# Kernel tuning notes

Hardware: AMD Instinct MI355X
Metric: run time of the kernel (lower is better)

## Reference

```python
import jax
import jax.numpy as jnp
from jax import lax

D_MODEL = 2048
BATCH = 16
SEQ = 256
DEPTH = 2
DEC_BATCH = 8
DEC_SEQ = 1024
PAST_LEN = 512

GRID_W = 64
N_BRANCH = 4
BRANCH_W = D_MODEL // N_BRANCH
NA_HEAD_DIM = 64
NA_HEADS = BRANCH_W // NA_HEAD_DIM
NA_WIN_ROWS = 8
NA_WIN_COLS = 16
RPB_ROWS = 2 * NA_WIN_ROWS - 1
RPB_COLS = 2 * NA_WIN_COLS - 1
ROPE_BASE = 10000.0
ATTN_BLOCK = 128
GMLP_CHUNK = 128
GMLP_GROUPS = 4
GMLP_GROUP_CH = BRANCH_W // GMLP_GROUPS
FNET_GROUPS = 4
FNET_GROUP_CH = BRANCH_W // FNET_GROUPS
POOL_WINDOWS = (2, 4, 8, 16)
POOL_GROUP_CH = BRANCH_W // len(POOL_WINDOWS)
MIX_WIDTH = N_BRANCH * BRANCH_W
D_FF = 4 * D_MODEL
EPS = 1e-6
NEG_INF = -1e30
IN_COLS = 7 * BRANCH_W + N_BRANCH * D_MODEL
SPLIT_POINTS = tuple(BRANCH_W * i for i in range(1, 8))


def rmsnorm(x, g):
    xf = x.astype(jnp.float32)
    y = xf * lax.rsqrt(jnp.mean(xf * xf, axis=-1, keepdims=True) + EPS)
    return (y * g.astype(jnp.float32)).astype(x.dtype)


def axial_angles(n):
    t = jnp.arange(n)
    pos = jnp.stack([t // GRID_W, t % GRID_W], axis=-1).astype(jnp.float32)
    half = NA_HEAD_DIM // 2
    inv = 1.0 / (ROPE_BASE ** (jnp.arange(0, half, 2, dtype=jnp.float32) / half))
    return pos[:, :, None] * inv


def apply_axial_rope(x, ang):
    B, N, H, Dh = x.shape
    xs = x.astype(jnp.float32).reshape(B, N, H, 2, 2, Dh // 4)
    cos = jnp.cos(ang)[None, :, None]
    sin = jnp.sin(ang)[None, :, None]
    x1 = xs[..., 0, :]
    x2 = xs[..., 1, :]
    out = jnp.stack([x1 * cos - x2 * sin, x1 * sin + x2 * cos], axis=-2)
    return out.reshape(x.shape).astype(x.dtype)


def context_attention(q, k, v):
    B, S, H, Dh = q.shape
    nb = S // ATTN_BLOCK
    scale = Dh ** -0.5
    kt = k.transpose(0, 2, 1, 3)
    vt = v.transpose(0, 2, 1, 3)
    qb = q.reshape(B, nb, ATTN_BLOCK, H, Dh).transpose(1, 0, 2, 3, 4)

    def block(qi):
        s = jnp.einsum('bqhd,bhkd->bhqk', qi, kt).astype(jnp.float32) * scale
        p = jax.nn.softmax(s, axis=-1).astype(vt.dtype)
        return jnp.einsum('bhqk,bhkd->bqhd', p, vt)

    o = lax.map(block, qb)
    return o.transpose(1, 0, 2, 3, 4).reshape(B, S, H * Dh), kt, vt


def latent_neighbourhood_attention(q, k, v, k_ctx, v_ctx, rpb):
    B, N, H, Dh = q.shape
    rows = N // GRID_W
    wr = min(NA_WIN_ROWS, rows)
    scale = Dh ** -0.5
    ang = axial_angles(N)
    qr = apply_axial_rope(q, ang).reshape(B, rows, GRID_W, H, Dh)
    kr = apply_axial_rope(k, ang).reshape(B, rows, GRID_W, H, Dh)
    qp = q.reshape(B, rows, GRID_W, H, Dh)
    vg = v.reshape(B, rows, GRID_W, H, Dh)
    cq = jnp.arange(GRID_W)
    cs = jnp.clip(cq - NA_WIN_COLS // 2, 0, GRID_W - NA_WIN_COLS)
    kc = jnp.arange(GRID_W)
    col_ok = (kc[None, :] >= cs[:, None]) & (kc[None, :] < cs[:, None] + NA_WIN_COLS)
    col_mask = jnp.where(col_ok, 0.0, NEG_INF).astype(jnp.float32)
    dc_idx = jnp.clip(kc[None, :] - cq[:, None], -(NA_WIN_COLS - 1), NA_WIN_COLS - 1) + NA_WIN_COLS - 1
    rpb_c = rpb[:, :, dc_idx]

    def row_block(r):
        rs = jnp.clip(r - NA_WIN_ROWS // 2, 0, rows - wr)
        q_r = lax.dynamic_index_in_dim(qr, r, axis=1, keepdims=False)
        qp_r = lax.dynamic_index_in_dim(qp, r, axis=1, keepdims=False)
        k_b = lax.dynamic_slice_in_dim(kr, rs, wr, axis=1)
        v_b = lax.dynamic_slice_in_dim(vg, rs, wr, axis=1)
        dr_idx = rs + jnp.arange(wr) - r + NA_WIN_ROWS - 1
        bias = jnp.take(rpb_c, dr_idx, axis=1).transpose(0, 2, 1, 3).astype(jnp.float32)
        bias = bias + col_mask[None, :, None, :]
        s_loc = jnp.einsum('bqhd,bwkhd->bhqwk', q_r, k_b).astype(jnp.float32) * scale + bias[None]
        s_ctx = jnp.einsum('bqhd,bhld->bhql', qp_r, k_ctx).astype(jnp.float32) * scale
        s = jnp.concatenate([s_loc.reshape(B, H, GRID_W, wr * GRID_W), s_ctx], axis=-1)
        p = jax.nn.softmax(s, axis=-1).astype(v.dtype)
        p_loc = p[..., :wr * GRID_W].reshape(B, H, GRID_W, wr, GRID_W)
        p_ctx = p[..., wr * GRID_W:]
        return (jnp.einsum('bhqwk,bwkhd->bqhd', p_loc, v_b)
                + jnp.einsum('bhql,bhld->bqhd', p_ctx, v_ctx))

    o = lax.map(row_block, jnp.arange(rows))
    return o.transpose(1, 0, 2, 3, 4).reshape(B, N, H * Dh)


def spatial_gating(u, vg, norm_g, w_s, b_s):
    B, N, _ = u.shape
    u = jax.nn.gelu(u)
    vg = rmsnorm(jax.nn.gelu(vg), norm_g)
    vc = vg.reshape(B, N // GMLP_CHUNK, GMLP_CHUNK, GMLP_GROUPS, GMLP_GROUP_CH)
    mixed = jnp.einsum('gpq,bnqgc->bnpgc', w_s, vc) + b_s.T[None, None, :, :, None]
    return u * mixed.reshape(B, N, BRANCH_W)


def fourier_mix(xf):
    B, N, _ = xf.shape
    z = xf.astype(jnp.float32).reshape(B, N, FNET_GROUPS, FNET_GROUP_CH)
    y = jnp.fft.fft2(z, axes=(1, 3), norm='ortho').real
    return y.reshape(B, N, BRANCH_W).astype(xf.dtype)


def multiscale_pool(xp, w_pool, pool_scale):
    B, N, _ = xp.shape
    xf = xp.astype(jnp.float32).reshape(B, N, len(POOL_WINDOWS), POOL_GROUP_CH)
    csum = jnp.concatenate([jnp.zeros_like(xf[:, :1]), jnp.cumsum(xf, axis=1)], axis=1)
    t = jnp.arange(N)
    means = []
    for gi, w in enumerate(POOL_WINDOWS):
        lo = jnp.clip(t - w // 2, 0, N - 1)
        hi = jnp.clip(t + w // 2 - 1, 0, N - 1)
        cg = csum[:, :, gi]
        s = jnp.take(cg, hi + 1, axis=1) - jnp.take(cg, lo, axis=1)
        means.append(s / (hi - lo + 1).astype(jnp.float32)[None, :, None])
    pooled = (jnp.stack(means, axis=2) - xf).astype(xp.dtype)
    y = jnp.einsum('bngc,gcd->bngd', pooled, w_pool).reshape(B, N, BRANCH_W)
    return y * pool_scale


def token_mixers(h, ctx_kv, w_in, b_gate, q_norm_g, k_norm_g, rpb, gmlp_norm_g,
                 w_spatial, b_spatial, w_pool, pool_scale, w_branch, w_out):
    B, N, _ = h.shape
    q, k, v, u, vg, xf, xp, gl = jnp.split(h @ w_in, SPLIT_POINTS, axis=-1)
    q = rmsnorm(q.reshape(B, N, NA_HEADS, NA_HEAD_DIM), q_norm_g)
    k = rmsnorm(k.reshape(B, N, NA_HEADS, NA_HEAD_DIM), k_norm_g)
    v = v.reshape(B, N, NA_HEADS, NA_HEAD_DIM)
    if ctx_kv is None:
        a, kt, vt = context_attention(q, k, v)
        kv = (kt, vt)
    else:
        a = latent_neighbourhood_attention(q, k, v, ctx_kv[0], ctx_kv[1], rpb)
        kv = None
    branches = (a,
                spatial_gating(u, vg, gmlp_norm_g, w_spatial, b_spatial),
                fourier_mix(xf),
                multiscale_pool(xp, w_pool, pool_scale))
    gates = jax.nn.sigmoid(gl + b_gate).reshape(B, N, N_BRANCH, D_MODEL)
    merged = gates[:, :, 0] * (branches[0] @ w_branch[0:BRANCH_W])
    for i in range(1, N_BRANCH):
        merged = merged + gates[:, :, i] * (branches[i] @ w_branch[i * BRANCH_W:(i + 1) * BRANCH_W])
    return merged @ w_out, kv


def trunk_layer(x, cond, ctx_kv, norm1_g, w_in, b_gate, q_norm_g, k_norm_g, rpb, gmlp_norm_g,
                w_spatial, b_spatial, w_pool, pool_scale, w_branch, w_out, norm2_g,
                w_mlp1, w_mlp2, w_ada, b_ada):
    m = jax.nn.silu(cond) @ w_ada + b_ada
    sh1, sc1, g1, sh2, sc2, g2 = [t[:, None, :] for t in jnp.split(m, 6, axis=-1)]
    h = rmsnorm(x, norm1_g) * (1 + sc1) + sh1
    mix, kv = token_mixers(h, ctx_kv, w_in, b_gate, q_norm_g, k_norm_g, rpb, gmlp_norm_g,
                           w_spatial, b_spatial, w_pool, pool_scale, w_branch, w_out)
    x = x + g1 * mix
    h2 = rmsnorm(x, norm2_g) * (1 + sc2) + sh2
    x = x + g2 * (jnp.square(jax.nn.relu(h2 @ w_mlp1)) @ w_mlp2)
    return x, kv


def setup_inputs(seed: int = 0) -> dict:
    key = jax.random.key(seed)
    ks = jax.random.split(key, 24)
    f32 = jnp.float32
    nrm = lambda k, shape, s: jax.random.normal(k, shape, f32) * s
    kv_shape = (DEC_BATCH, DEPTH, NA_HEADS, PAST_LEN, NA_HEAD_DIM)
    return {
        'x_prompt': nrm(ks[0], (BATCH, SEQ, D_MODEL), 1.0),
        'x_sample': nrm(ks[1], (DEC_BATCH, DEC_SEQ, D_MODEL), 1.0),
        'cache_k': nrm(ks[2], kv_shape, 1.0),
        'cache_v': nrm(ks[3], kv_shape, 1.0),
        'c': nrm(ks[4], (DEC_BATCH, D_MODEL), 1.0),
        'c_ctx': nrm(ks[5], (D_MODEL,), 1.0),
        'norm1_g': 1.0 + nrm(ks[6], (DEPTH, D_MODEL), 0.02),
        'w_in': nrm(ks[7], (DEPTH, D_MODEL, IN_COLS), D_MODEL ** -0.5),
        'b_gate': nrm(ks[8], (DEPTH, N_BRANCH * D_MODEL), 0.02),
        'q_norm_g': 1.0 + nrm(ks[9], (DEPTH, NA_HEAD_DIM), 0.02),
        'k_norm_g': 1.0 + nrm(ks[10], (DEPTH, NA_HEAD_DIM), 0.02),
        'rpb': nrm(ks[11], (DEPTH, NA_HEADS, RPB_ROWS, RPB_COLS), 0.1),
        'gmlp_norm_g': 1.0 + nrm(ks[12], (DEPTH, BRANCH_W), 0.02),
        'w_spatial': nrm(ks[13], (DEPTH, GMLP_GROUPS, GMLP_CHUNK, GMLP_CHUNK), GMLP_CHUNK ** -0.5),
        'b_spatial': 1.0 + nrm(ks[14], (DEPTH, GMLP_GROUPS, GMLP_CHUNK), 0.02),
        'w_pool': nrm(ks[15], (DEPTH, len(POOL_WINDOWS), POOL_GROUP_CH, POOL_GROUP_CH), POOL_GROUP_CH ** -0.5),
        'pool_scale': 1.0 + nrm(ks[16], (DEPTH, BRANCH_W), 0.02),
        'w_branch': nrm(ks[17], (DEPTH, MIX_WIDTH, D_MODEL), BRANCH_W ** -0.5),
        'w_out': nrm(ks[18], (DEPTH, D_MODEL, D_MODEL), D_MODEL ** -0.5),
        'norm2_g': 1.0 + nrm(ks[19], (DEPTH, D_MODEL), 0.02),
        'w_mlp1': nrm(ks[20], (DEPTH, D_MODEL, D_FF), D_MODEL ** -0.5),
        'w_mlp2': nrm(ks[21], (DEPTH, D_FF, D_MODEL), D_FF ** -0.5),
        'w_ada': nrm(ks[22], (DEPTH, D_MODEL, 6 * D_MODEL), D_MODEL ** -0.5),
        'b_ada': nrm(ks[23], (DEPTH, 6 * D_MODEL), 0.02),
    }


def reference(x_prompt, x_sample, cache_k, cache_v, c, c_ctx, norm1_g, w_in, b_gate,
              q_norm_g, k_norm_g, rpb, gmlp_norm_g, w_spatial, b_spatial, w_pool, pool_scale,
              w_branch, w_out, norm2_g, w_mlp1, w_mlp2, w_ada, b_ada):
    layer_weights = (norm1_g, w_in, b_gate, q_norm_g, k_norm_g, rpb, gmlp_norm_g, w_spatial,
                     b_spatial, w_pool, pool_scale, w_branch, w_out, norm2_g, w_mlp1, w_mlp2,
                     w_ada, b_ada)
    yp = x_prompt
    new_k = []
    new_v = []
    for l in range(DEPTH):
        yp, (k_l, v_l) = trunk_layer(yp, c_ctx[None, :], None, *[w[l] for w in layer_weights])
        new_k.append(k_l)
        new_v.append(v_l)
    ys = x_sample
    for l in range(DEPTH):
        ys, _ = trunk_layer(ys, c, (cache_k[:, l], cache_v[:, l]), *[w[l] for w in layer_weights])
    new_cache_k = jnp.stack(new_k, axis=1)
    new_cache_v = jnp.stack(new_v, axis=1)
    return (yp, ys, new_cache_k, new_cache_v)
```

## Files before the change

kernel.hip:

```cpp
#include <hip/hip_runtime.h>
#include <hip/hip_cooperative_groups.h>
#include <cstdio>
#include <cstdint>
namespace cg = cooperative_groups;


#ifndef N_LAUNCH_MODE
#define N_LAUNCH_MODE 1
#endif

#define LAS __attribute__((address_space(3)))
typedef unsigned short bf16_t;
typedef short bf16x8 __attribute__((ext_vector_type(8)));
typedef float f32x4 __attribute__((ext_vector_type(4)));
typedef float f32x2 __attribute__((ext_vector_type(2)));
typedef unsigned u32x4 __attribute__((ext_vector_type(4)));
typedef unsigned u32x2 __attribute__((ext_vector_type(2)));

constexpr int DM = 2048, NTOK = 12288, NCTXT = 4096, DFF = 8192, INC = 11776;
constexpr int NCOND = 9;
constexpr size_t MiB = 1u << 20;
constexpr size_t O_CTL = 0, O_WINT = 1 * MiB, O_WBT = 97 * MiB, O_WOT = 113 * MiB, O_W1T = 129 * MiB, O_W2T = 193 * MiB,
                 O_WFN = 257 * MiB, O_WBD = 261 * MiB, O_BDP = 265 * MiB, O_CS = 266 * MiB, O_DFT256 = 267 * MiB, O_DFT1024 = 268 * MiB,
                 O_WSB = 272 * MiB, O_MODP = 273 * MiB, O_MOD = 287 * MiB, O_CK = 288 * MiB, O_VTC = 296 * MiB, O_H = 304 * MiB,
// ... 337 lines not shown
        scale(acc, u, base + seg - 1, true, wr, wc, fr, fq);
    }
    __device__ __forceinline__ void operator()(f32x4 (&acc)[2][2][4][2], const Unit& u, int wr, int wc, int fr, int fq) const {
        asm volatile("" : "+v"(fr), "+v"(fq));
        const int sp = u.aux & 2, kh = u.aux & 1, jt = u.aux >> 2;
        const int tidp = (wr * 4 + wc) * 64 + fq * 16 + fr;
        unsigned long long* sbs = (unsigned long long*)(S + (size_t)jt * 65536 + kh * 32768) + (size_t)tidp * 2;
        unsigned long long* sb = (unsigned long long*)(S + (size_t)jt * 65536 + (1 - kh) * 32768) + (size_t)tidp * 2;
        scale(acc, u, sp ? kh * 2 + 1 : 3, false, wr, wc, fr, fq);
        if (sp) { ho_send(acc, sbs, flags + jt * 16 + kh * 8, tidp); ho_wait(flags + jt * 16 + (1 - kh) * 8, tidp); }
        const int col0 = u.ocol + wc * 32 + 8 * fq;
        if (sp) {
            f32x4 pv[4][2][2];
#pragma unroll
            for (int m = 0; m < 4; ++m)
#pragma unroll
                for (int bj = 0; bj < 2; ++bj) { pv[m][bj][0] = ho_get(sb, m, bj, 0); pv[m][bj][1] = ho_get(sb, m, bj, 1); }
#pragma unroll
            for (int m = 0; m < 4; ++m) { const size_t row = (size_t)(u.orow0 + wr * 64 + m * 16 + fr);
#pragma unroll
                for (int bj = 0; bj < 2; ++bj) *(u32x4*)(merged + row * DM + col0 + bj * 128) = pack8(acc[0][bj][m][0] + pv[m][bj][0], acc[0][bj][m][1] + pv[m][bj][1]); }
        } else {
#pragma unroll
            for (int ai = 0; ai < 2; ++ai)
#pragma unroll
                for (int m = 0; m < 4; ++m) { const size_t row = (size_t)((ai ? u.orow1 : u.orow0) + wr * 64 + m * 16 + fr);
#pragma unroll
                    for (int bj = 0; bj < 2; ++bj) *(u32x4*)(merged + row * DM + col0 + bj * 128) = pack8(acc[ai][bj][m][0], acc[ai][bj][m][1]); }
        }
    }
};
}

__device__ __forceinline__ void transpose_item(const float* W, int N, int k0, int n0, bf16_t* D, int ldo, int dn0, int dk0, LAS float* scr, int lane) {
#pragma unroll 8
    for (int i = 0; i < 32; ++i) { const int kk = 2 * i + (lane >> 5); scr[kk * 33 + (lane & 31)] = W[(size_t)(k0 + kk) * N + n0 + (lane & 31)]; }
    LDS_WAIT(); asm volatile("" ::: "memory");
    const int c = lane & 7;
#pragma unroll
    for (int j = 0; j < 4; ++j) { const int n = (lane >> 3) + 8 * j; const LAS float* s = scr + (8 * c) * 33 + n;
        u32x4 o; o.x = cvt_pk_bf16(s[0 * 33], s[1 * 33]); o.y = cvt_pk_bf16(s[2 * 33], s[3 * 33]); o.z = cvt_pk_bf16(s[4 * 33], s[5 * 33]); o.w = cvt_pk_bf16(s[6 * 33], s[7 * 33]);
        *(u32x4*)(D + (size_t)(dn0 + n) * ldo + dk0 + 8 * c) = o; }
    LDS_WAIT(); asm volatile("" ::: "memory");
}

__device__ __forceinline__ void phase_p0(const Args& a, LAS unsigned char* lds, int tid, int lane, int wave, int G, int bid) {
    unsigned char* ws = a.ws;
    LAS float* scr = (LAS float*)(lds + wave * 16384);
    const int gw = bid * 8 + wave, NGW = G * 8;
    if (bid == 0 && tid < 16) ((unsigned*)(ws + O_CTL))[64 * tid] = 0u;
    if (bid == 0 && tid < 32) ((unsigned*)(ws + O_CTL))[1024 + 64 * tid] = 0u;
    constexpr int IT_WIN = 32 * 368, IT_WBR = 32 * 64, IT_WOUT = 32 * 64, IT_W1 = 32 * 256, IT_W2 = 128 * 64, IT_L = IT_WIN + IT_WBR + IT_WOUT + IT_W1 + IT_W2;
    constexpr int IT_CV = 128 * 16;
    for (int it = gw; it < 2 * IT_L + IT_CV; it += NGW) {
        if (it >= 2 * IT_L) {
            const int r = it - 2 * IT_L, mtx = r >> 4, kb = (r >> 1) & 7, nb = r & 1;
            transpose_item(a.in[I_CV] + (size_t)mtx * 512 * 64, 64, kb * 64, nb * 32, (bf16_t*)(ws + O_VTC) + (size_t)mtx * 64 * 512, 512, nb * 32, kb * 64, scr, lane);
            continue;
        }
        const int l = it / IT_L; int r = it % IT_L;
        if (r < IT_WIN) {
            const int kb = r / 368, nb = r % 368, k0 = kb * 64, n0 = nb * 32;
            const float* W = a.in[I_WIN] + (size_t)l * DM * INC;
            if (n0 >= 2560 && n0 < 3072) {
                const int g = (n0 - 2560) >> 7, c0 = (n0 - 2560) & 127;
                bf16_t* D = (bf16_t*)(ws + O_WFN) + ((size_t)(l * 4 + g) * 2048) * 128;
#pragma unroll 8
                for (int i = 0; i < 32; ++i) { const int kk = 2 * i + (lane >> 5); D[(size_t)(k0 + kk) * 128 + c0 + (lane & 31)] = f2bf(W[(size_t)(k0 + kk) * INC + n0 + (lane & 31)]); }
            } else {
                const int dn0 = n0 < 2560 ? n0 : n0 + 512;
                transpose_item(W, INC, k0, n0, (bf16_t*)(ws + O_WINT) + (size_t)l * 12288 * 2048, 2048, dn0, k0, scr, lane);
            }
            continue;
        } r -= IT_WIN;
        if (r < IT_WBR) {
            const int kb = r / 64, nb = r % 64, k0 = kb * 64, n0 = nb * 32;
            const float* W = a.in[I_WBR] + (size_t)l * DM * DM;
            if (k0 < 1536) transpose_item(W, DM, k0, n0, (bf16_t*)(ws + O_WBT) + (size_t)l * DM * DM, 2048, n0, k0, scr, lane);
            else transpose_item(W, DM, k0, n0, (bf16_t*)(ws + O_WBD) + (size_t)l * DM * 512, 512, n0, k0 - 1536, scr, lane);
            continue;
        } r -= IT_WBR;
        if (r < IT_WOUT) { const int kb = r / 64, nb = r % 64; transpose_item(a.in[I_WOUT] + (size_t)l * DM * DM, DM, kb * 64, nb * 32, (bf16_t*)(ws + O_WOT) + (size_t)l * DM * DM, 2048, nb * 32, kb * 64, scr, lane); continue; } r -= IT_WOUT;
        if (r < IT_W1) { const int kb = r / 256, nb = r % 256; transpose_item(a.in[I_W1] + (size_t)l * DM * DFF, DFF, kb * 64, nb * 32, (bf16_t*)(ws + O_W1T) + (size_t)l * DFF * DM, 2048, nb * 32, kb * 64, scr, lane); continue; } r -= IT_W1;
        { const int kb = r / 64, nb = r % 64; transpose_item(a.in[I_W2] + (size_t)l * DFF * DM, DM, kb * 64, nb * 32, (bf16_t*)(ws + O_W2T) + (size_t)l * DM * DFF, 8192, nb * 32, kb * 64, scr, lane); }
    }
    const int gt = bid * 512 + tid, NGT = G * 512;
    for (int i = gt; i < 2 * 512 * 512; i += NGT) {
        const int l = i >> 18, c = (i >> 9) & 511, d = i & 511; float v = 0.f;
        if ((c >> 7) == (d >> 7)) v = a.in[I_WPOOL][(((size_t)l * 4 + (c >> 7)) * 128 + (c & 127)) * 128 + (d & 127)] * a.in[I_PSC][l * 512 + d];
        ((bf16_t*)(ws + O_BDP))[i] = f2bf(v);
// ... 32 lines not shown
                for (int c = 0; c < NCOND; ++c) acc[c] += w[u] * scr[c * 128 + d0b + u]; }
#pragma unroll
        for (int c = 0; c < NCOND; ++c) *(f32x4*)((float*)(ws + O_MODP) + ((size_t)(dch * 2 + l) * NCOND + c) * 12288 + j0) = acc[c];
        LDS_WAIT(); asm volatile("" ::: "memory");
    }
}

__device__ __forceinline__ void phase_p1_modreduce(const Args& a, int tid, int G, int bid) {
    const int gt = bid * 512 + tid, NGT = G * 512;
    const float* P = (const float*)(a.ws + O_MODP); float* M = (float*)(a.ws + O_MOD);
    for (int i = gt; i < 2 * NCOND * 2048; i += NGT) {
        const int l = i / (NCOND * 2048), cond = (i / 2048) % NCOND, col = i & 2047;
        float m[6];
#pragma unroll
        for (int s = 0; s < 6; ++s) { float v = a.in[I_BADA][l * 12288 + s * 2048 + col]; float pp[16];
#pragma unroll
            for (int dch = 0; dch < 16; ++dch) pp[dch] = P[((size_t)(dch * 2 + l) * NCOND + cond) * 12288 + s * 2048 + col];
#pragma unroll
            for (int dch = 0; dch < 16; ++dch) v += pp[dch];
            m[s] = v; }
        float* o = M + ((size_t)(l * NCOND + cond) * 6) * 2048 + col;
        o[0] = a.in[I_N1G][l * 2048 + col] * (1.f + m[1]); o[2048] = m[0]; o[2 * 2048] = m[2];
        o[3 * 2048] = a.in[I_N2G][l * 2048 + col] * (1.f + m[4]); o[4 * 2048] = m[3]; o[5 * 2048] = m[5];
    }
}

__device__ __forceinline__ void phase_norm(const Args& a, int l, int which, bool from_input, int lane, int wave, int G, int bid) {
    const int gw = bid * 8 + wave, NGW = G * 8;
    bf16_t* H = (bf16_t*)(a.ws + O_H);
    const int chunk = (NTOK + NGW - 1) / NGW;
    int row = gw * chunk; const int rend = (row + chunk) < NTOK ? (row + chunk) : NTOK;
    if (row >= rend) return;
#define NORM_XPTR(r) (from_input ? ((r) < NCTXT ? a.in[I_XP] + (size_t)(r) * DM : a.in[I_XS] + (size_t)((r) - NCTXT) * DM) : a.out + (size_t)(r) * DM)
    f32x4 v[8], av[8], sv[8]; int ccond = -1;
    { const float* xr = NORM_XPTR(row);
#pragma unroll
      for (int j = 0; j < 8; ++j) v[j] = *(const f32x4*)(xr + j * 256 + lane * 4); }
    for (; row < rend; ++row) {
        f32x4 vn[8];
        if (row + 1 < rend) { const float* xr = NORM_XPTR(row + 1);
#pragma unroll
            for (int j = 0; j < 8; ++j) vn[j] = *(const f32x4*)(xr + j * 256 + lane * 4); }
        const int cond = row < NCTXT ? 0 : 1 + ((row - NCTXT) >> 10);
        if (cond != ccond) { ccond = cond; const float* ap = (const float*)(a.ws + O_MOD) + ((size_t)(l * NCOND + cond) * 6 + which) * 2048;
#pragma unroll
            for (int j = 0; j < 8; ++j) { av[j] = *(const f32x4*)(ap + j * 256 + lane * 4); sv[j] = *(const f32x4*)(ap + 2048 + j * 256 + lane * 4); } }
        float s = 0.f;
#pragma unroll
        for (int j = 0; j < 8; ++j) s += (v[j][0] * v[j][0] + v[j][1] * v[j][1]) + (v[j][2] * v[j][2] + v[j][3] * v[j][3]);
        const float r = rsqrtf(wave_sum(s) * (1.0f / DM) + 1e-6f);
#pragma unroll
        for (int j = 0; j < 8; ++j) { const f32x4 o = v[j] * r * av[j] + sv[j]; u32x2 w; w.x = cvt_pk_bf16(o[0], o[1]); w.y = cvt_pk_bf16(o[2], o[3]);
            *(u32x2*)(H + (size_t)row * DM + j * 256 + lane * 4) = w; }
#pragma unroll
        for (int j = 0; j < 8; ++j) v[j] = vn[j];
    }
#undef NORM_XPTR
}

template <bool SCALE>
__device__ __forceinline__ void transpose128(const bf16_t* src, int ld_src, bf16_t* dst, int ld_dst, LAS unsigned char* lds, int tid, const LAS float* rtab, const float* gvec) {
    LAS bf16_t* T = (LAS bf16_t*)lds;
    u32x4 vv[4];
#pragma unroll
    for (int j = 0; j < 4; ++j) { const int ch = tid + j * 512, row = ch >> 4, cc = ch & 15; vv[j] = *(const u32x4*)(src + (size_t)row * ld_src + cc * 8); }
    f32x4 g0 = {0.f, 0.f, 0.f, 0.f}, g1 = {0.f, 0.f, 0.f, 0.f};
    if (SCALE) { const int cc = tid & 15; g0 = *(const f32x4*)(gvec + cc * 8); g1 = *(const f32x4*)(gvec + cc * 8 + 4); }
#pragma unroll
    for (int j = 0; j < 4; ++j) { const int ch = tid + j * 512, row = ch >> 4, cc = ch & 15;
        u32x4 v = vv[j];
        if (SCALE) { const float r = rtab[row];
            v.x = cvt_pk_bf16(bflo(v.x) * r * g0[0], bfhi(v.x) * r * g0[1]); v.y = cvt_pk_bf16(bflo(v.y) * r * g0[2], bfhi(v.y) * r * g0[3]);
            v.z = cvt_pk_bf16(bflo(v.z) * r * g1[0], bfhi(v.z) * r * g1[1]); v.w = cvt_pk_bf16(bflo(v.w) * r * g1[2], bfhi(v.w) * r * g1[3]); }
        *(LAS u32x4*)(T + row * 136 + cc * 8) = v; }
    __syncthreads();
#pragma unroll
    for (int j = 0; j < 4; ++j) { const int ch = tid + j * 512, c = ch & 127, qc = ch >> 7;
        unsigned short e[8];
#pragma unroll
        for (int k = 0; k < 8; ++k) e[k] = T[(qc * 8 + k) * 136 + c];
        u32x4 o; o.x = e[0] | ((unsigned)e[1] << 16); o.y = e[2] | ((unsigned)e[3] << 16); o.z = e[4] | ((unsigned)e[5] << 16); o.w = e[6] | ((unsigned)e[7] << 16);
        *(u32x4*)(dst + (size_t)c * ld_dst + qc * 8) = o; }
    __syncthreads();
}

template <int W>
__device__ __forceinline__ void pool_rows(const bf16_t* base, bf16_t* outp, int pos0, int npos, int tl0, int tsub) {
#pragma unroll 2
    for (int it = 0; it < 16; ++it) {
        const int tl = tl0 + it * 4 + tsub, pos = pos0 + tl;
        int lo = pos - (W >> 1); if (lo < 0) lo = 0; int hi = pos + (W >> 1) - 1; if (hi > npos - 1) hi = npos - 1;
        u32x4 x[W];
#pragma unroll
        for (int j = 0; j < W; ++j) { int p = pos - (W >> 1) + j; p = p < lo ? lo : (p > hi ? hi : p); x[j] = *(const u32x4*)(base + (size_t)p * 4096); }
        float s[8] = {0.f, 0.f, 0.f, 0.f, 0.f, 0.f, 0.f, 0.f};
#pragma unroll
        for (int j = 0; j < W; ++j) { const int p = pos - (W >> 1) + j; const float wgt = (p >= lo && p <= hi) ? 1.f : 0.f;
            s[0] += wgt * bflo(x[j].x); s[1] += wgt * bfhi(x[j].x); s[2] += wgt * bflo(x[j].y); s[3] += wgt * bfhi(x[j].y);
            s[4] += wgt * bflo(x[j].z); s[5] += wgt * bfhi(x[j].z); s[6] += wgt * bflo(x[j].w); s[7] += wgt * bfhi(x[j].w); }
        const u32x4 xc = x[W >> 1]; const float inv = 1.0f / (float)(hi - lo + 1);
        u32x4 o; o.x = cvt_pk_bf16(s[0] * inv - bflo(xc.x), s[1] * inv - bfhi(xc.x)); o.y = cvt_pk_bf16(s[2] * inv - bflo(xc.y), s[3] * inv - bfhi(xc.y));
        o.z = cvt_pk_bf16(s[4] * inv - bflo(xc.z), s[5] * inv - bfhi(xc.z)); o.w = cvt_pk_bf16(s[6] * inv - bflo(xc.w), s[7] * inv - bfhi(xc.w));
        *(u32x4*)(outp + (size_t)tl * 2048) = o;
    }
}

__device__ __forceinline__ void phase_prep(const Args& a, int l, LAS unsigned char* lds, int tid, int lane, int wave, int G, int bid) {
    unsigned char* ws = a.ws;
    const bf16_t* Zm = (const bf16_t*)(ws + O_ZM);
    unsigned* qctr = (unsigned*)(ws + O_CTL) + 64 * (8 + l);
    LAS int* qslot = (LAS int*)(lds + 131072 + 128);
    for (;;) {
        __syncthreads();
        if (tid == 0) *qslot = (int)atomicAdd(qctr, 1u);
        __syncthreads();
// ... 2 lines not shown
        const bool ctx = tt < 32; const int bb = ctx ? (tt >> 1) : ((tt - 32) >> 3); const int pos0 = ctx ? (tt & 1) * 128 : ((tt - 32) & 7) * 128; const int npos = ctx ? 256 : 1024;
        const int tok0 = tt * 128;
        if (task == 0) {
            const int j = lane & 7, hd = lane >> 3;
            const f32x4 gq0 = *(const f32x4*)(a.in[I_QNG] + l * 64 + j * 8), gq1 = *(const f32x4*)(a.in[I_QNG] + l * 64 + j * 8 + 4);
            const f32x4 gk0 = *(const f32x4*)(a.in[I_KNG] + l * 64 + j * 8), gk1 = *(const f32x4*)(a.in[I_KNG] + l * 64 + j * 8 + 4);
            const int ax = j >> 2; const bool isx2 = (j & 2) != 0; const int i0 = (j & 1) * 8;
            float invf[8];
#pragma unroll
            for (int e = 0; e < 8; ++e) invf[e] = __builtin_amdgcn_exp2f(-(float)(i0 + e) * (13.287712379549449f / 16.0f));
#pragma unroll 1
            for (int tb = 0; tb < 4; ++tb) {
                u32x4 qw4[4], kw4[4];
#pragma unroll
                for (int u = 0; u < 4; ++u) { const int tok = tok0 + wave * 16 + tb * 4 + u; qw4[u] = *(const u32x4*)(Zm + (size_t)tok * 4096 + lane * 8); kw4[u] = *(const u32x4*)(Zm + (size_t)tok * 4096 + 512 + lane * 8); }
#pragma unroll
                for (int u = 0; u < 4; ++u) {
                    const int tl = wave * 16 + tb * 4 + u, tok = tok0 + tl, pos = pos0 + tl;
                    const u32x4 qw = qw4[u], kw = kw4[u];
                    float q[8] = {bflo(qw.x), bfhi(qw.x), bflo(qw.y), bfhi(qw.y), bflo(qw.z), bfhi(qw.z), bflo(qw.w), bfhi(qw.w)};
                    float k[8] = {bflo(kw.x), bfhi(kw.x), bflo(kw.y), bfhi(kw.y), bflo(kw.z), bfhi(kw.z), bflo(kw.w), bfhi(kw.w)};
                    float sq = 0.f, sk = 0.f;
#pragma unroll
                    for (int e = 0; e < 8; ++e) { sq += q[e] * q[e]; sk += k[e] * k[e]; }
                    sq += __shfl_xor(sq, 1); sq += __shfl_xor(sq, 2); sq += __shfl_xor(sq, 4);
                    sk += __shfl_xor(sk, 1); sk += __shfl_xor(sk, 2); sk += __shfl_xor(sk, 4);
                    const float rq = rsqrtf(sq * (1.f / 64.f) + 1e-6f), rk = rsqrtf(sk * (1.f / 64.f) + 1e-6f);
#pragma unroll
                    for (int e = 0; e < 8; ++e) { q[e] *= rq * (e < 4 ? gq0[e & 3] : gq1[e & 3]); k[e] *= rk * (e < 4 ? gk0[e & 3] : gk1[e & 3]); }
                    { u32x4 o; o.x = cvt_pk_bf16(q[0] * 0.125f, q[1] * 0.125f); o.y = cvt_pk_bf16(q[2] * 0.125f, q[3] * 0.125f); o.z = cvt_pk_bf16(q[4] * 0.125f, q[5] * 0.125f); o.w = cvt_pk_bf16(q[6] * 0.125f, q[7] * 0.125f);
                      *(u32x4*)((bf16_t*)(ws + O_QP) + (size_t)tok * 512 + lane * 8) = o; }
                    if (ctx) {
                        u32x4 o; o.x = cvt_pk_bf16(k[0], k[1]); o.y = cvt_pk_bf16(k[2], k[3]); o.z = cvt_pk_bf16(k[4], k[5]); o.w = cvt_pk_bf16(k[6], k[7]);
                        *(u32x4*)((bf16_t*)(ws + O_KB) + (size_t)tok * 512 + lane * 8) = o;
                        float* ok = a.out + OUTK + ((((size_t)bb * 2 + l) * 8 + hd) * 256 + pos) * 64 + j * 8;
                        *(f32x4*)ok = (f32x4){k[0], k[1], k[2], k[3]}; *(f32x4*)(ok + 4) = (f32x4){k[4], k[5], k[6], k[7]};
                    } else {
                        const float p = (float)(ax == 0 ? (pos >> 6) : (pos & 63));
                        float qr[8], kr[8];
#pragma unroll
                        for (int e = 0; e < 8; ++e) {
                            const float ang = p * invf[e]; const float cs = __cosf(ang), sn = __sinf(ang);
                            const float pq = __shfl_xor(q[e], 2), pk = __shfl_xor(k[e], 2);
                            qr[e] = q[e] * cs + (isx2 ? pq : -pq) * sn; kr[e] = k[e] * cs + (isx2 ? pk : -pk) * sn;
                        }
                        u32x4 o; o.x = cvt_pk_bf16(qr[0] * 0.125f, qr[1] * 0.125f); o.y = cvt_pk_bf16(qr[2] * 0.125f, qr[3] * 0.125f); o.z = cvt_pk_bf16(qr[4] * 0.125f, qr[5] * 0.125f); o.w = cvt_pk_bf16(qr[6] * 0.125f, qr[7] * 0.125f);
                        *(u32x4*)((bf16_t*)(ws + O_QR) + (size_t)(tok - NCTXT) * 512 + lane * 8) = o;
                        u32x4 o2; o2.x = cvt_pk_bf16(kr[0], kr[1]); o2.y = cvt_pk_bf16(kr[2], kr[3]); o2.z = cvt_pk_bf16(kr[4], kr[5]); o2.w = cvt_pk_bf16(kr[6], kr[7]);
                        *(u32x4*)((bf16_t*)(ws + O_KB) + (size_t)tok * 512 + lane * 8) = o2;
                    }
                }
            }
        } else if (task == 1) {
            bf16_t* vt = (bf16_t*)(ws + O_VT) + (ctx ? (size_t)bb * 512 * 256 : (size_t)16 * 512 * 256 + (size_t)bb * 512 * 1024) + pos0;
            if (ctx) {
                const int j = lane & 7, hd = lane >> 3;
#pragma unroll 1
                for (int tb = 0; tb < 2; ++tb) {
                    u32x4 w8[8];
#pragma unroll
                    for (int u = 0; u < 8; ++u) w8[u] = *(const u32x4*)(Zm + (size_t)(tok0 + wave * 16 + tb * 8 + u) * 4096 + 1024 + lane * 8);
#pragma unroll
                    for (int u = 0; u < 8; ++u) { const int pos = pos0 + wave * 16 + tb * 8 + u; const u32x4 w = w8[u];
                        float* ov = a.out + OUTV + ((((size_t)bb * 2 + l) * 8 + hd) * 256 + pos) * 64 + j * 8;
                        *(f32x4*)ov = (f32x4){bflo(w.x), bfhi(w.x), bflo(w.y), bfhi(w.y)}; *(f32x4*)(ov + 4) = (f32x4){bflo(w.z), bfhi(w.z), bflo(w.w), bfhi(w.w)}; }
                }
            }
            for (int sub = 0; sub < 4; ++sub)
                transpose128<false>(Zm + (size_t)tok0 * 4096 + 1024 + sub * 128, 4096, vt + (size_t)sub * 128 * npos, npos, lds, tid, nullptr, nullptr);
        } else if (task == 2) {
            LAS float* rtab = (LAS float*)(lds + 40960);
#pragma unroll 1
            for (int tb = 0; tb < 2; ++tb) {
                u32x4 w8[8];
#pragma unroll
                for (int u = 0; u < 8; ++u) w8[u] = *(const u32x4*)(Zm + (size_t)(tok0 + wave * 16 + tb * 8 + u) * 4096 + 2048 + lane * 8);
#pragma unroll
                for (int u = 0; u < 8; ++u) { const u32x4 w = w8[u];
                    float s = bflo(w.x) * bflo(w.x) + bfhi(w.x) * bfhi(w.x) + bflo(w.y) * bflo(w.y) + bfhi(w.y) * bfhi(w.y) + bflo(w.z) * bflo(w.z) + bfhi(w.z) * bfhi(w.z) + bflo(w.w) * bflo(w.w) + bfhi(w.w) * bfhi(w.w);
                    s = wave_sum(s); if (lane == 0) rtab[wave * 16 + tb * 8 + u] = rsqrtf(s * (1.f / 512.f) + 1e-6f); }
            }
            __syncthreads();
            for (int sub = 0; sub < 4; ++sub)
                transpose128<true>(Zm + (size_t)tok0 * 4096 + 2048 + sub * 128, 4096, (bf16_t*)(ws + O_VNT) + ((size_t)tt * 512 + sub * 128) * 128, 128, lds, tid, rtab, a.in[I_GNG] + l * 512 + sub * 128);
        } else if (task == 3 || task == 4) {
            const int part = task - 3;
            bf16_t* tb = (bf16_t*)(ws + O_TT) + (ctx ? (size_t)bb * 512 * 512 : (size_t)16 * 512 * 512 + (size_t)bb * 512 * 2048) + part * npos + pos0;
            for (int sub = 0; sub < 4; ++sub)
                transpose128<false>(Zm + (size_t)tok0 * 4096 + 2560 + part * 512 + sub * 128, 4096, tb + (size_t)sub * 128 * 2 * npos, 2 * npos, lds, tid, nullptr, nullptr);
        } else {
            const int gi = wave & 3, half = wave >> 2, tsub = lane >> 4, c8 = gi * 16 + (lane & 15);
            const bf16_t* base = Zm + (size_t)(tok0 - pos0) * 4096 + 3584 + c8 * 8;
            bf16_t* outp = (bf16_t*)(ws + O_BR) + (size_t)tok0 * 2048 + 1536 + c8 * 8;
            if (gi == 0) pool_rows<2>(base, outp, pos0, npos, half * 64, tsub);
            else if (gi == 1) pool_rows<4>(base, outp, pos0, npos, half * 64, tsub);
            else if (gi == 2) pool_rows<8>(base, outp, pos0, npos, half * 64, tsub);
            else pool_rows<16>(base, outp, pos0, npos, half * 64, tsub);
        }
    }
}

#define MFMA16(a, b, c) __builtin_amdgcn_mfma_f32_16x16x32_bf16(a, b, c, 0, 0, 0)
struct KVF { bf16x8 k[4]; bf16x8 v[4]; };
struct KVOff { unsigned k0, k1, v[4]; };
__device__ __forceinline__ KVOff kv_off(int ldk, int ldv, int lane) {
    const int i = lane & 15, g = lane >> 4; const int ko0 = 8 * (i >> 2) + (i & 3);
    KVOff o; o.k0 = (unsigned)(ko0 * ldk + 8 * g) * 2u; o.k1 = o.k0 + (unsigned)(4 * ldk) * 2u;
#pragma unroll
    for (int dt = 0; dt < 4; ++dt) o.v[dt] = (unsigned)((16 * dt + i) * ldv + 8 * g) * 2u;
    return o;
}
__device__ __forceinline__ void kv_load(KVF& f, const bf16_t* kp, const bf16_t* vp, const KVOff& o) {
    const char* kc = (const char*)kp; const char* vc = (const char*)vp;
    f.k[0] = *(const bf16x8*)(kc + o.k0); f.k[1] = *(const bf16x8*)(kc + o.k0 + 64); f.k[2] = *(const bf16x8*)(kc + o.k1); f.k[3] = *(const bf16x8*)(kc + o.k1 + 64);
#pragma unroll
    for (int dt = 0; dt < 4; ++dt) f.v[dt] = *(const bf16x8*)(vc + o.v[dt]);
}
struct QSt { f32x4 o[4]; float m, lsum; };
__device__ __forceinline__ void attn_step(const KVF& f, const bf16x8 (&qf)[2], const float (&sb)[8], bool use_sb, QSt& st) {
    f32x4 s0 = {0.f, 0.f, 0.f, 0.f}, s1 = {0.f, 0.f, 0.f, 0.f};
    s0 = MFMA16(f.k[0], qf[0], s0); s0 = MFMA16(f.k[1], qf[1], s0);
    s1 = MFMA16(f.k[2], qf[0], s1); s1 = MFMA16(f.k[3], qf[1], s1);
    float s[8] = {s0[0], s0[1], s0[2], s0[3], s1[0], s1[1], s1[2], s1[3]};
    if (use_sb) {
#pragma unroll
        for (int e = 0; e < 8; ++e) s[e] = sb[e] < -1e29f ? -3e30f : s[e] + sb[e];
    }
    float mx = fmaxf(fmaxf(fmaxf(s[0], s[1]), fmaxf(s[2], s[3])), fmaxf(fmaxf(s[4], s[5]), fmaxf(s[6], s[7])));
    mx = fmaxf(mx, __shfl_xor(mx, 16)); mx = fmaxf(mx, __shfl_xor(mx, 32));
    const float mn = fmaxf(st.m, mx); const float alpha = fast_exp(st.m - mn); st.m = mn;
    float ps = 0.f;
#pragma unroll
    for (int e = 0; e < 8; ++e) { s[e] = fast_exp(s[e] - mn); ps += s[e]; }
    st.lsum = st.lsum * alpha + ps;
#pragma unroll
    for (int dt = 0; dt < 4; ++dt) st.o[dt] *= alpha;
    u32x4 pw; pw.x = cvt_pk_bf16(s[0], s[1]); pw.y = cvt_pk_bf16(s[2], s[3]); pw.z = cvt_pk_bf16(s[4], s[5]); pw.w = cvt_pk_bf16(s[6], s[7]);
    const bf16x8 pf = __builtin_bit_cast(bf16x8, pw);
#pragma unroll
    for (int dt = 0; dt < 4; ++dt) st.o[dt] = MFMA16(f.v[dt], pf, st.o[dt]);
}
__device__ __forceinline__ void attn_step2(const KVF& f0, const KVF& f1, const bf16x8 (&qf)[2], QSt& st) {
// ... 24 lines not shown
    for (int dt = 0; dt < 4; ++dt) { u32x2 w2; w2.x = cvt_pk_bf16(st.o[dt][0] * inv, st.o[dt][1] * inv); w2.y = cvt_pk_bf16(st.o[dt][2] * inv, st.o[dt][3] * inv); *(u32x2*)(op + 16 * dt) = w2; }
}
__device__ __forceinline__ void local_bias(float (&sb)[8], const LAS float* tab, int dr, int kc0, int g, int cq, int cs) {
    asm volatile("" : "+v"(g));
#pragma unroll
    for (int e = 0; e < 8; ++e) { const int kc = kc0 + 8 * g + e; const bool vis = (kc >= cs) && (kc < cs + 16);
        const float bv = tab[dr * 32 + (vis ? (kc - cq + 15) : 15)]; sb[e] = vis ? bv : -1e30f; }
}

__device__ __forceinline__ void attn_item(const Args& a, int l, int item, int lane, LAS float* tab) {
    unsigned char* ws = a.ws;
    const int q = lane & 15, g = lane >> 4;
    QSt sA, sB;
#pragma unroll
    for (int dt = 0; dt < 4; ++dt) { sA.o[dt] = (f32x4){0.f, 0.f, 0.f, 0.f}; sB.o[dt] = (f32x4){0.f, 0.f, 0.f, 0.f}; }
    sA.m = -1e30f; sA.lsum = 0.f; sB.m = -1e30f; sB.lsum = 0.f;
    float nb0[8];
    int tokq, h;
    if (item < 2048) {
        const int bb = item >> 8; h = (item >> 5) & 7; const int r = (item >> 1) & 15, p = item & 1;
        tokq = NCTXT + bb * 1024 + r * 64 + 32 * p + q;
        bf16x8 qA[2], qB[2];
        { const bf16_t* pp = (const bf16_t*)(ws + O_QP) + (size_t)tokq * 512 + h * 64 + 8 * g; qA[0] = *(const bf16x8*)pp; qA[1] = *(const bf16x8*)(pp + 32); qB[0] = *(const bf16x8*)(pp + 16 * 512); qB[1] = *(const bf16x8*)(pp + 16 * 512 + 32); }
        const bf16_t* ck = (const bf16_t*)(ws + O_CK) + (((size_t)bb * 2 + l) * 8 + h) * 512 * 64;
        const bf16_t* cv = (const bf16_t*)(ws + O_VTC) + (((size_t)bb * 2 + l) * 8 + h) * 64 * 512;
        int rs = r - 4; if (rs < 0) rs = 0; if (rs > 8) rs = 8;
        const int cqA = 32 * p + q, cqB = cqA + 16; int csA = cqA - 8; if (csA < 0) csA = 0; if (csA > 48) csA = 48; int csB = cqB - 8; if (csB < 0) csB = 0; if (csB > 48) csB = 48;
        { const float* rpb = a.in[I_RPB] + (size_t)(l * 8 + h) * 15 * 31;
          float tv[8];
#pragma unroll
          for (int u = 0; u < 8; ++u) { const int i = lane + 64 * u; tv[u] = i < 465 ? rpb[i] : 0.f; }
#pragma unroll
          for (int u = 0; u < 8; ++u) { const int i = lane + 64 * u; if (i < 465) { const int rr = (i * 2115) >> 16; tab[rr * 32 + (i - rr * 31)] = tv[u]; } } }
        const bf16_t* kl = (const bf16_t*)(ws + O_KB) + (size_t)(NCTXT + bb * 1024) * 512 + h * 64;
        const bf16_t* vl = (const bf16_t*)(ws + O_VT) + (size_t)16 * 512 * 256 + ((size_t)bb * 512 + h * 64) * 1024;
        KVF f0, f1; KVOff oc = kv_off(64, 512, lane);
#pragma unroll 1
        for (int kb = 0; kb < 16; kb += 2) {
            kv_load(f0, ck + (size_t)kb * 32 * 64, cv + kb * 32, oc);
            kv_load(f1, ck + (size_t)(kb + 1) * 32 * 64, cv + (kb + 1) * 32, oc);
            attn_step2(f0, f1, qA, sA); attn_step2(f0, f1, qB, sB);
        }
        { const bf16_t* p2 = (const bf16_t*)(ws + O_QR) + (size_t)(tokq - NCTXT) * 512 + h * 64 + 8 * g; qA[0] = *(const bf16x8*)p2; qA[1] = *(const bf16x8*)(p2 + 32); qB[0] = *(const bf16x8*)(p2 + 16 * 512); qB[1] = *(const bf16x8*)(p2 + 16 * 512 + 32); }
        oc = kv_off(512, 1024, lane);
        const int kcA = (32 * p - 8) < 0 ? 0 : (32 * p - 8), kcB = (32 * p + 8) > 32 ? 32 : (32 * p + 8);
#pragma unroll 1
        for (int wi = 0; wi < 8; ++wi) {
            const int dr = rs + wi - r + 7; const int key0 = (rs + wi) * 64;
            kv_load(f0, kl + (size_t)(key0 + kcA) * 512, vl + key0 + kcA, oc);
            kv_load(f1, kl + (size_t)(key0 + kcB) * 512, vl + key0 + kcB, oc);
            local_bias(nb0, tab, dr, kcA, g, cqA, csA); attn_step(f0, qA, nb0, true, sA);
            local_bias(nb0, tab, dr, kcB, g, cqB, csB); attn_step(f1, qB, nb0, true, sB);
        }
    } else {
        const int it = item - 2048; const int bb = it >> 6; h = (it >> 3) & 7; const int qb = it & 7;
        tokq = bb * 256 + qb * 32 + q;
        bf16x8 qpA[2], qpB[2];
        { const bf16_t* pp = (const bf16_t*)(ws + O_QP) + (size_t)tokq * 512 + h * 64 + 8 * g; qpA[0] = *(const bf16x8*)pp; qpA[1] = *(const bf16x8*)(pp + 32); qpB[0] = *(const bf16x8*)(pp + 16 * 512); qpB[1] = *(const bf16x8*)(pp + 16 * 512 + 32); }
        const bf16_t* kl = (const bf16_t*)(ws + O_KB) + (size_t)(bb * 256) * 512 + h * 64;
        const bf16_t* vl = (const bf16_t*)(ws + O_VT) + ((size_t)bb * 512 + h * 64) * 256;
        KVF f0, f1; const KVOff oc = kv_off(512, 256, lane);
#pragma unroll 1
        for (int kb = 0; kb < 8; kb += 2) {
            kv_load(f0, kl + (size_t)kb * 32 * 512, vl + kb * 32, oc);
            kv_load(f1, kl + (size_t)(kb + 1) * 32 * 512, vl + (kb + 1) * 32, oc);
            attn_step2(f0, f1, qpA, sA); attn_step2(f0, f1, qpB, sB);
        }
    }
    bf16_t* op = (bf16_t*)(ws + O_BR) + (size_t)tokq * 2048 + h * 64 + 4 * g;
    attn_store(sA, op); attn_store(sB, op + (size_t)16 * 2048);
}

__device__ __forceinline__ void gmlp_item(const Args& a, int l, int item, int lane) {
    unsigned char* ws = a.ws;
    const int tt = item >> 4, gg = (item >> 2) & 3, pb = item & 3;
    const int i = lane & 15, g = lane >> 4;
    const bf16_t* A = (const bf16_t*)(ws + O_VNT) + ((size_t)tt * 512 + gg * 128) * 128;
    const bf16_t* B = (const bf16_t*)(ws + O_WSB) + ((size_t)(l * 4 + gg) * 128 + pb * 32) * 128;
    f32x4 acc[8][2];
#pragma unroll
    for (int mi = 0; mi < 8; ++mi) { acc[mi][0] = (f32x4){0.f, 0.f, 0.f, 0.f}; acc[mi][1] = (f32x4){0.f, 0.f, 0.f, 0.f}; }
    const unsigned offA = (unsigned)(i * 128 + 8 * g) * 2u, offB = offA;
    const char* Ac = (const char*)A; const char* Bc = (const char*)B;
#define GM_LOAD(af, b0, b1, ks) do { b0 = *(const bf16x8*)(Bc + offB + (ks) * 64); b1 = *(const bf16x8*)(Bc + offB + 16 * 256 + (ks) * 64); \
        _Pragma("unroll") for (int mi = 0; mi < 8; ++mi) af[mi] = *(const bf16x8*)(Ac + offA + mi * 16 * 256 + (ks) * 64); } while (0)
#define GM_MMA(af, b0, b1) do { _Pragma("unroll") for (int mi = 0; mi < 8; ++mi) { acc[mi][0] = MFMA16(af[mi], b0, acc[mi][0]); acc[mi][1] = MFMA16(af[mi], b1, acc[mi][1]); } } while (0)
    bf16x8 afA[8], afB[4], bA0, bA1, bB0, bB1;
#define GM_LOADH(af, b0, b1, ks) do { b0 = *(const bf16x8*)(Bc + offB + (ks) * 64); b1 = *(const bf16x8*)(Bc + offB + 16 * 256 + (ks) * 64); \
        _Pragma("unroll") for (int mi = 0; mi < 4; ++mi) af[mi] = *(const bf16x8*)(Ac + offA + mi * 16 * 256 + (ks) * 64); } while (0)
#define GM_STEP(ks, last) do { \
        _Pragma("unroll") for (int mi = 0; mi < 4; ++mi) afA[mi] = afB[mi]; bA0 = bB0; bA1 = bB1; \
        _Pragma("unroll") for (int mi = 4; mi < 8; ++mi) afA[mi] = *(const bf16x8*)(Ac + offA + mi * 16 * 256 + (ks) * 64); \
        if (!(last)) GM_LOADH(afB, bB0, bB1, (ks) + 1); \
        GM_MMA(afA, bA0, bA1); } while (0)
    GM_LOADH(afB, bB0, bB1, 0);
    GM_STEP(0, false); GM_STEP(1, false); GM_STEP(2, false); GM_STEP(3, true);
#undef GM_LOADH
#undef GM_STEP
// ... 217 lines not shown
```

Measured before the change: 3.742 ms.

## Store attention K head-major and V in 8-key granule tiles; deepen norm prefetch

Attention keys are now written head-major (contiguous 64-dim rows per head), and values, including the cached context values, go into an 8-key granule layout. Each lane's K/V fragment loads then read contiguous 16-byte chunks instead of strided rows, which should improve coalescing in the neighbourhood and context attention loops. The RMSNorm phase also prefetches two rows ahead instead of one. This touches the producer (projection epilogue, transpose helpers) and the consumer offsets together, so any indexing mismatch would corrupt results, and the deeper prefetch raises register pressure.

Measured after the change: 3.728 ms (median of 2 runs). No clear change (-0.4%).

```diff
diff --git a/kernel.hip b/kernel.hip
--- a/kernel.hip
+++ b/kernel.hip
@@ -393,7 +393,7 @@
 };
 }
 
-__device__ __forceinline__ void transpose_item(const float* W, int N, int k0, int n0, bf16_t* D, int ldo, int dn0, int dk0, LAS float* scr, int lane) {
+__device__ __forceinline__ void transpose_item(const float* W, int N, int k0, int n0, bf16_t* D, int ldo, int dn0, int dk0, LAS float* scr, int lane, bool gran = false) {
 #pragma unroll 8
     for (int i = 0; i < 32; ++i) { const int kk = 2 * i + (lane >> 5); scr[kk * 33 + (lane & 31)] = W[(size_t)(k0 + kk) * N + n0 + (lane & 31)]; }
     LDS_WAIT(); asm volatile("" ::: "memory");
@@ -401,7 +401,8 @@
 #pragma unroll
     for (int j = 0; j < 4; ++j) { const int n = (lane >> 3) + 8 * j; const LAS float* s = scr + (8 * c) * 33 + n;
         u32x4 o; o.x = cvt_pk_bf16(s[0 * 33], s[1 * 33]); o.y = cvt_pk_bf16(s[2 * 33], s[3 * 33]); o.z = cvt_pk_bf16(s[4 * 33], s[5 * 33]); o.w = cvt_pk_bf16(s[6 * 33], s[7 * 33]);
-        *(u32x4*)(D + (size_t)(dn0 + n) * ldo + dk0 + 8 * c) = o; }
+        if (gran) *(u32x4*)(D + ((size_t)((dk0 + 8 * c) >> 3) * 64 + (dn0 + n)) * 8) = o;
+        else *(u32x4*)(D + (size_t)(dn0 + n) * ldo + dk0 + 8 * c) = o; }
     LDS_WAIT(); asm volatile("" ::: "memory");
 }
 
@@ -416,7 +417,7 @@
     for (int it = gw; it < 2 * IT_L + IT_CV; it += NGW) {
         if (it >= 2 * IT_L) {
             const int r = it - 2 * IT_L, mtx = r >> 4, kb = (r >> 1) & 7, nb = r & 1;
-            transpose_item(a.in[I_CV] + (size_t)mtx * 512 * 64, 64, kb * 64, nb * 32, (bf16_t*)(ws + O_VTC) + (size_t)mtx * 64 * 512, 512, nb * 32, kb * 64, scr, lane);
+            transpose_item(a.in[I_CV] + (size_t)mtx * 512 * 64, 64, kb * 64, nb * 32, (bf16_t*)(ws + O_VTC) + (size_t)mtx * 64 * 512, 512, nb * 32, kb * 64, scr, lane, true);
             continue;
         }
         const int l = it / IT_L; int r = it % IT_L;
@@ -515,15 +516,18 @@
     int row = gw * chunk; const int rend = (row + chunk) < NTOK ? (row + chunk) : NTOK;
     if (row >= rend) return;
 #define NORM_XPTR(r) (from_input ? ((r) < NCTXT ? a.in[I_XP] + (size_t)(r) * DM : a.in[I_XS] + (size_t)((r) - NCTXT) * DM) : a.out + (size_t)(r) * DM)
-    f32x4 v[8], av[8], sv[8]; int ccond = -1;
+    f32x4 v[8], vn[8], av[8], sv[8]; int ccond = -1;
     { const float* xr = NORM_XPTR(row);
 #pragma unroll
       for (int j = 0; j < 8; ++j) v[j] = *(const f32x4*)(xr + j * 256 + lane * 4); }
+    if (row + 1 < rend) { const float* xr = NORM_XPTR(row + 1);
+#pragma unroll
+      for (int j = 0; j < 8; ++j) vn[j] = *(const f32x4*)(xr + j * 256 + lane * 4); }
     for (; row < rend; ++row) {
-        f32x4 vn[8];
-        if (row + 1 < rend) { const float* xr = NORM_XPTR(row + 1);
-#pragma unroll
-            for (int j = 0; j < 8; ++j) vn[j] = *(const f32x4*)(xr + j * 256 + lane * 4); }
+        f32x4 vnn[8];
+        if (row + 2 < rend) { const float* xr = NORM_XPTR(row + 2);
+#pragma unroll
+            for (int j = 0; j < 8; ++j) vnn[j] = *(const f32x4*)(xr + j * 256 + lane * 4); }
         const int cond = row < NCTXT ? 0 : 1 + ((row - NCTXT) >> 10);
         if (cond != ccond) { ccond = cond; const float* ap = (const float*)(a.ws + O_MOD) + ((size_t)(l * NCOND + cond) * 6 + which) * 2048;
 #pragma unroll
@@ -536,12 +540,12 @@
         for (int j = 0; j < 8; ++j) { const f32x4 o = v[j] * r * av[j] + sv[j]; u32x2 w; w.x = cvt_pk_bf16(o[0], o[1]); w.y = cvt_pk_bf16(o[2], o[3]);
             *(u32x2*)(H + (size_t)row * DM + j * 256 + lane * 4) = w; }
 #pragma unroll
-        for (int j = 0; j < 8; ++j) v[j] = vn[j];
+        for (int j = 0; j < 8; ++j) { v[j] = vn[j]; vn[j] = vnn[j]; }
     }
 #undef NORM_XPTR
 }
 
-template <bool SCALE>
+template <bool SCALE, bool GRAN = false>
 __device__ __forceinline__ void transpose128(const bf16_t* src, int ld_src, bf16_t* dst, int ld_dst, LAS unsigned char* lds, int tid, const LAS float* rtab, const float* gvec) {
     LAS bf16_t* T = (LAS bf16_t*)lds;
     u32x4 vv[4];
@@ -563,7 +567,8 @@
 #pragma unroll
         for (int k = 0; k < 8; ++k) e[k] = T[(qc * 8 + k) * 136 + c];
         u32x4 o; o.x = e[0] | ((unsigned)e[1] << 16); o.y = e[2] | ((unsigned)e[3] << 16); o.z = e[4] | ((unsigned)e[5] << 16); o.w = e[6] | ((unsigned)e[7] << 16);
-        *(u32x4*)(dst + (size_t)c * ld_dst + qc * 8) = o; }
+        if (GRAN) { const int cg = ld_dst + c; *(u32x4*)(dst + ((size_t)(cg >> 6) * 1536 + qc) * 512 + (cg & 63) * 8) = o; }
+        else *(u32x4*)(dst + (size_t)c * ld_dst + qc * 8) = o; }
     __syncthreads();
 }
 
@@ -632,7 +637,7 @@
                       *(u32x4*)((bf16_t*)(ws + O_QP) + (size_t)tok * 512 + lane * 8) = o; }
                     if (ctx) {
                         u32x4 o; o.x = cvt_pk_bf16(k[0], k[1]); o.y = cvt_pk_bf16(k[2], k[3]); o.z = cvt_pk_bf16(k[4], k[5]); o.w = cvt_pk_bf16(k[6], k[7]);
-                        *(u32x4*)((bf16_t*)(ws + O_KB) + (size_t)tok * 512 + lane * 8) = o;
+                        *(u32x4*)((bf16_t*)(ws + O_KB) + ((size_t)hd * 12288 + tok) * 64 + j * 8) = o;
                         float* ok = a.out + OUTK + ((((size_t)bb * 2 + l) * 8 + hd) * 256 + pos) * 64 + j * 8;
                         *(f32x4*)ok = (f32x4){k[0], k[1], k[2], k[3]}; *(f32x4*)(ok + 4) = (f32x4){k[4], k[5], k[6], k[7]};
                     } else {
@@ -647,12 +652,12 @@
                         u32x4 o; o.x = cvt_pk_bf16(qr[0] * 0.125f, qr[1] * 0.125f); o.y = cvt_pk_bf16(qr[2] * 0.125f, qr[3] * 0.125f); o.z = cvt_pk_bf16(qr[4] * 0.125f, qr[5] * 0.125f); o.w = cvt_pk_bf16(qr[6] * 0.125f, qr[7] * 0.125f);
                         *(u32x4*)((bf16_t*)(ws + O_QR) + (size_t)(tok - NCTXT) * 512 + lane * 8) = o;
                         u32x4 o2; o2.x = cvt_pk_bf16(kr[0], kr[1]); o2.y = cvt_pk_bf16(kr[2], kr[3]); o2.z = cvt_pk_bf16(kr[4], kr[5]); o2.w = cvt_pk_bf16(kr[6], kr[7]);
-                        *(u32x4*)((bf16_t*)(ws + O_KB) + (size_t)tok * 512 + lane * 8) = o2;
+                        *(u32x4*)((bf16_t*)(ws + O_KB) + ((size_t)hd * 12288 + tok) * 64 + j * 8) = o2;
                     }
                 }
             }
         } else if (task == 1) {
-            bf16_t* vt = (bf16_t*)(ws + O_VT) + (ctx ? (size_t)bb * 512 * 256 : (size_t)16 * 512 * 256 + (size_t)bb * 512 * 1024) + pos0;
+            bf16_t* vt = (bf16_t*)(ws + O_VT) + (size_t)(tok0 >> 3) * 512;
             if (ctx) {
                 const int j = lane & 7, hd = lane >> 3;
 #pragma unroll 1
@@ -667,7 +672,7 @@
                 }
             }
             for (int sub = 0; sub < 4; ++sub)
-                transpose128<false>(Zm + (size_t)tok0 * 4096 + 1024 + sub * 128, 4096, vt + (size_t)sub * 128 * npos, npos, lds, tid, nullptr, nullptr);
+                transpose128<false, true>(Zm + (size_t)tok0 * 4096 + 1024 + sub * 128, 4096, vt, sub * 128, lds, tid, nullptr, nullptr);
         } else if (task == 2) {
             LAS float* rtab = (LAS float*)(lds + 40960);
 #pragma unroll 1
@@ -703,11 +708,11 @@
 #define MFMA16(a, b, c) __builtin_amdgcn_mfma_f32_16x16x32_bf16(a, b, c, 0, 0, 0)
 struct KVF { bf16x8 k[4]; bf16x8 v[4]; };
 struct KVOff { unsigned k0, k1, v[4]; };
-__device__ __forceinline__ KVOff kv_off(int ldk, int ldv, int lane) {
+__device__ __forceinline__ KVOff kv_off(int lane) {
     const int i = lane & 15, g = lane >> 4; const int ko0 = 8 * (i >> 2) + (i & 3);
-    KVOff o; o.k0 = (unsigned)(ko0 * ldk + 8 * g) * 2u; o.k1 = o.k0 + (unsigned)(4 * ldk) * 2u;
-#pragma unroll
-    for (int dt = 0; dt < 4; ++dt) o.v[dt] = (unsigned)((16 * dt + i) * ldv + 8 * g) * 2u;
+    KVOff o; o.k0 = (unsigned)(ko0 * 64 + 8 * g) * 2u; o.k1 = o.k0 + 512u;
+#pragma unroll
+    for (int dt = 0; dt < 4; ++dt) o.v[dt] = (unsigned)(g * 1024 + dt * 256 + i * 16);
     return o;
 }
 __device__ __forceinline__ void kv_load(KVF& f, const bf16_t* kp, const bf16_t* vp, const KVOff& o) {
@@ -798,23 +803,22 @@
           for (int u = 0; u < 8; ++u) { const int i = lane + 64 * u; tv[u] = i < 465 ? rpb[i] : 0.f; }
 #pragma unroll
           for (int u = 0; u < 8; ++u) { const int i = lane + 64 * u; if (i < 465) { const int rr = (i * 2115) >> 16; tab[rr * 32 + (i - rr * 31)] = tv[u]; } } }
-        const bf16_t* kl = (const bf16_t*)(ws + O_KB) + (size_t)(NCTXT + bb * 1024) * 512 + h * 64;
-        const bf16_t* vl = (const bf16_t*)(ws + O_VT) + (size_t)16 * 512 * 256 + ((size_t)bb * 512 + h * 64) * 1024;
-        KVF f0, f1; KVOff oc = kv_off(64, 512, lane);
+        const bf16_t* kl = (const bf16_t*)(ws + O_KB) + ((size_t)h * 12288 + NCTXT + bb * 1024) * 64;
+        const bf16_t* vl = (const bf16_t*)(ws + O_VT) + ((size_t)h * 1536 + (NCTXT + bb * 1024) / 8) * 512;
+        KVF f0, f1; const KVOff oc = kv_off(lane);
 #pragma unroll 1
         for (int kb = 0; kb < 16; kb += 2) {
-            kv_load(f0, ck + (size_t)kb * 32 * 64, cv + kb * 32, oc);
-            kv_load(f1, ck + (size_t)(kb + 1) * 32 * 64, cv + (kb + 1) * 32, oc);
+            kv_load(f0, ck + (size_t)kb * 32 * 64, cv + (size_t)kb * 4 * 512, oc);
+            kv_load(f1, ck + (size_t)(kb + 1) * 32 * 64, cv + (size_t)(kb + 1) * 4 * 512, oc);
             attn_step2(f0, f1, qA, sA); attn_step2(f0, f1, qB, sB);
         }
         { const bf16_t* p2 = (const bf16_t*)(ws + O_QR) + (size_t)(tokq - NCTXT) * 512 + h * 64 + 8 * g; qA[0] = *(const bf16x8*)p2; qA[1] = *(const bf16x8*)(p2 + 32); qB[0] = *(const bf16x8*)(p2 + 16 * 512); qB[1] = *(const bf16x8*)(p2 + 16 * 512 + 32); }
-        oc = kv_off(512, 1024, lane);
         const int kcA = (32 * p - 8) < 0 ? 0 : (32 * p - 8), kcB = (32 * p + 8) > 32 ? 32 : (32 * p + 8);
 #pragma unroll 1
         for (int wi = 0; wi < 8; ++wi) {
             const int dr = rs + wi - r + 7; const int key0 = (rs + wi) * 64;
-            kv_load(f0, kl + (size_t)(key0 + kcA) * 512, vl + key0 + kcA, oc);
-            kv_load(f1, kl + (size_t)(key0 + kcB) * 512, vl + key0 + kcB, oc);
+            kv_load(f0, kl + (size_t)(key0 + kcA) * 64, vl + (size_t)((key0 + kcA) >> 3) * 512, oc);
+            kv_load(f1, kl + (size_t)(key0 + kcB) * 64, vl + (size_t)((key0 + kcB) >> 3) * 512, oc);
             local_bias(nb0, tab, dr, kcA, g, cqA, csA); attn_step(f0, qA, nb0, true, sA);
             local_bias(nb0, tab, dr, kcB, g, cqB, csB); attn_step(f1, qB, nb0, true, sB);
         }
@@ -823,13 +827,13 @@
         tokq = bb * 256 + qb * 32 + q;
         bf16x8 qpA[2], qpB[2];
         { const bf16_t* pp = (const bf16_t*)(ws + O_QP) + (size_t)tokq * 512 + h * 64 + 8 * g; qpA[0] = *(const bf16x8*)pp; qpA[1] = *(const bf16x8*)(pp + 32); qpB[0] = *(const bf16x8*)(pp + 16 * 512); qpB[1] = *(const bf16x8*)(pp + 16 * 512 + 32); }
-        const bf16_t* kl = (const bf16_t*)(ws + O_KB) + (size_t)(bb * 256) * 512 + h * 64;
-        const bf16_t* vl = (const bf16_t*)(ws + O_VT) + ((size_t)bb * 512 + h * 64) * 256;
-        KVF f0, f1; const KVOff oc = kv_off(512, 256, lane);
+        const bf16_t* kl = (const bf16_t*)(ws + O_KB) + ((size_t)h * 12288 + bb * 256) * 64;
+        const bf16_t* vl = (const bf16_t*)(ws + O_VT) + ((size_t)h * 1536 + bb * 32) * 512;
+        KVF f0, f1; const KVOff oc = kv_off(lane);
 #pragma unroll 1
         for (int kb = 0; kb < 8; kb += 2) {
-            kv_load(f0, kl + (size_t)kb * 32 * 512, vl + kb * 32, oc);
-            kv_load(f1, kl + (size_t)(kb + 1) * 32 * 512, vl + (kb + 1) * 32, oc);
+            kv_load(f0, kl + (size_t)kb * 32 * 64, vl + (size_t)kb * 4 * 512, oc);
+            kv_load(f1, kl + (size_t)(kb + 1) * 32 * 64, vl + (size_t)(kb + 1) * 4 * 512, oc);
             attn_step2(f0, f1, qpA, sA); attn_step2(f0, f1, qpB, sB);
         }
     }
```
